# Optimization experiments

Measured on AMD Instinct MI355X. Metric: run time of the kernel, lower is better.

The kernel has to match this reference:

```python
"""One layer of a hybrid autoregressive decoder trunk.

Layer (sandwich RMSNorm around every sub-layer, macaron half-step FFNs):
  x = x + 1/2 * PostNorm(SwiGLU_1(PreNorm(x)))
  x = x +       PostNorm(Mixer(PreNorm(x)))
  x = x + 1/2 * PostNorm(SwiGLU_2(PreNorm(x)))
Mixer = parallel head groups (Hymba style) behind ONE combined input projection:
  columns [0:512)     -> multi-scale causal pooling mixer (PoolFormer style), 4 channel groups,
                         trailing windows 2/4/8/16 via cumulative sums, minus the token,
                         per-group linear map, per-channel scale
  columns [512:1280)  -> sliding-window (128) GQA with per-head attention sinks (gpt-oss style),
                         8 query heads / 2 kv heads, head_dim 64, partial rotary (first 16 dims,
                         theta 500000), computed in banded 128-query blocks
  each group output is RMS-normalised, concatenated (1024 wide) and mapped by ONE output projection.
Inputs: x (BATCH, SEQ, D_MODEL) float32, positions (BATCH, SEQ) int32, per-layer weights stacked on a
leading DEPTH axis. Output: (BATCH, SEQ, D_MODEL).
"""
import jax, jax.numpy as jnp
from jax import lax

D_MODEL = 1024
BATCH = 4
SEQ = 8192
DEPTH = 1

POOL_WINDOWS = (2, 4, 8, 16)
POOL_WIDTH = D_MODEL // 2
POOL_GROUP = POOL_WIDTH // len(POOL_WINDOWS)
HEAD_DIM = 64
N_HEADS = (D_MODEL // 2) // HEAD_DIM
N_KV_HEADS = 2
ATTN_WIDTH = N_HEADS * HEAD_DIM
KV_WIDTH = N_KV_HEADS * HEAD_DIM
WINDOW = 128
BLOCK = 128
ROPE_THETA = 500000.0
ROT_DIM = HEAD_DIM // 4
MIX_WIDTH = POOL_WIDTH + ATTN_WIDTH
IN_WIDTH = POOL_WIDTH + ATTN_WIDTH + 2 * KV_WIDTH
D_FF = 2816
EPS = 1e-6
NEG_INF = -1e30


def rms_norm(x, g):
    xf = x.astype(jnp.float32)
    y = xf * lax.rsqrt(jnp.mean(xf * xf, axis=-1, keepdims=True) + EPS)
    return (y * g.astype(jnp.float32)).astype(x.dtype)


def swiglu(h, w_gu, w_down):
    gate, up = jnp.split(h @ w_gu, 2, axis=-1)
    return (jax.nn.silu(gate) * up) @ w_down


def pool_mix(u, w_pool, pool_scale):
    B, S, C = u.shape
    uf = u.astype(jnp.float32)
    cs = jnp.concatenate([jnp.zeros((B, 1, C), jnp.float32), jnp.cumsum(uf, axis=1)], axis=1)
    t = jnp.arange(S)
    outs = []
    for g, w in enumerate(POOL_WINDOWS):
        lo, hi = g * POOL_GROUP, (g + 1) * POOL_GROUP
        start = jnp.maximum(t + 1 - w, 0)
        cnt = (t + 1 - start).astype(jnp.float32)
        csg = cs[:, :, lo:hi]
        mean = (csg[:, 1:] - csg[:, start]) / cnt[None, :, None]
        outs.append(mean - uf[:, :, lo:hi])
    d = jnp.stack(outs, axis=2).astype(u.dtype)
    y = jnp.einsum('bsgc,gcd->bsgd', d, w_pool).reshape(B, S, POOL_WIDTH)
    return y * pool_scale


def apply_partial_rope(x, cos, sin):
    half = ROT_DIM // 2
    x1, x2 = x[..., :half], x[..., half:ROT_DIM]
    rot = jnp.concatenate([x1 * cos - x2 * sin, x2 * cos + x1 * sin], axis=-1)
    return jnp.concatenate([rot, x[..., ROT_DIM:]], axis=-1)


def swa_with_sinks(q, k, v, sinks):
    B, S = q.shape[0], q.shape[1]
    nb = S // BLOCK
    G = N_HEADS // N_KV_HEADS
    qb = q.reshape(B, nb, BLOCK, N_KV_HEADS, G, HEAD_DIM)
    pad = ((0, 0), (BLOCK, 0), (0, 0), (0, 0))
    kp = jnp.pad(k, pad).reshape(B, nb + 1, BLOCK, N_KV_HEADS, HEAD_DIM)
    vp = jnp.pad(v, pad).reshape(B, nb + 1, BLOCK, N_KV_HEADS, HEAD_DIM)
    kb = jnp.concatenate([kp[:, :-1], kp[:, 1:]], axis=2)
    vb = jnp.concatenate([vp[:, :-1], vp[:, 1:]], axis=2)
    s = jnp.einsum('bnqkgd,bnjkd->bnkgqj', qb, kb,
                   preferred_element_type=jnp.float32) * (HEAD_DIM ** -0.5)
    qi = jnp.arange(BLOCK)[:, None]
    kj = jnp.arange(2 * BLOCK)[None, :]
    diff = qi + BLOCK - kj
    band = (diff >= 0) & (diff < WINDOW)
    key_abs = jnp.arange(nb)[:, None] * BLOCK - BLOCK + kj
    valid = band[None] & (key_abs >= 0)[:, None, :]
    s = jnp.where(valid[None, :, None, None], s, NEG_INF)
    sink = jnp.broadcast_to(sinks.astype(jnp.float32).reshape(1, 1, N_KV_HEADS, G, 1, 1),
                            s.shape[:-1] + (1,))
    p = jax.nn.softmax(jnp.concatenate([s, sink], axis=-1), axis=-1)[..., :-1]
    o = jnp.einsum('bnkgqj,bnjkd->bnqkgd', p.astype(v.dtype), vb)
    return o.reshape(B, S, ATTN_WIDTH)


def token_mixer(h, cos, sin, w_in, w_pool, pool_scale, sinks, g_pool, g_attn, w_out):
    B, S, _ = h.shape
    z = h @ w_in
    u = z[..., :POOL_WIDTH]
    q = z[..., POOL_WIDTH:MIX_WIDTH].reshape(B, S, N_HEADS, HEAD_DIM)
    k = z[..., MIX_WIDTH:MIX_WIDTH + KV_WIDTH].reshape(B, S, N_KV_HEADS, HEAD_DIM)
    v = z[..., MIX_WIDTH + KV_WIDTH:].reshape(B, S, N_KV_HEADS, HEAD_DIM)
    pool_out = pool_mix(u, w_pool, pool_scale)
    q = apply_partial_rope(q, cos, sin)
    k = apply_partial_rope(k, cos, sin)
    attn_out = swa_with_sinks(q, k, v, sinks)
    y = jnp.concatenate([rms_norm(pool_out, g_pool), rms_norm(attn_out, g_attn)], axis=-1)
    return y @ w_out


def setup_inputs(seed: int = 0) -> dict:
    key = jax.random.key(seed)
    ks = jax.random.split(key, 24)
    f32 = jnp.float32

    def w(k, shape, fan_in):
        return jax.random.normal(k, shape, f32) * fan_in ** -0.5

    def gain(k, n):
        return 1.0 + 0.05 * jax.random.normal(k, (DEPTH, n), f32)

    x = jax.random.normal(ks[0], (BATCH, SEQ, D_MODEL), f32)
    offset = jax.random.randint(ks[1], (BATCH, 1), 0, 4096, jnp.int32)
    positions = offset + jnp.arange(SEQ, dtype=jnp.int32)[None, :]
    return {
        "x": x,
        "positions": positions,
        "ffn1_pre": gain(ks[2], D_MODEL),
        "ffn1_w_gu": w(ks[3], (DEPTH, D_MODEL, 2 * D_FF), D_MODEL),
        "ffn1_w_down": w(ks[4], (DEPTH, D_FF, D_MODEL), D_FF),
        "ffn1_post": gain(ks[5], D_MODEL),
        "mix_pre": gain(ks[6], D_MODEL),
        "w_in": w(ks[7], (DEPTH, D_MODEL, IN_WIDTH), D_MODEL),
        "w_pool": w(ks[8], (DEPTH, len(POOL_WINDOWS), POOL_GROUP, POOL_GROUP), POOL_GROUP),
        "pool_scale": 0.5 + 0.05 * jax.random.normal(ks[9], (DEPTH, POOL_WIDTH), f32),
        "sinks": 0.5 * jax.random.normal(ks[10], (DEPTH, N_HEADS), f32),
        "g_pool": gain(ks[11], POOL_WIDTH),
        "g_attn": gain(ks[12], ATTN_WIDTH),
        "w_out": w(ks[13], (DEPTH, MIX_WIDTH, D_MODEL), MIX_WIDTH),
        "mix_post": gain(ks[14], D_MODEL),
        "ffn2_pre": gain(ks[15], D_MODEL),
        "ffn2_w_gu": w(ks[16], (DEPTH, D_MODEL, 2 * D_FF), D_MODEL),
        "ffn2_w_down": w(ks[17], (DEPTH, D_FF, D_MODEL), D_FF),
        "ffn2_post": gain(ks[18], D_MODEL),
    }


def reference(x, positions, ffn1_pre, ffn1_w_gu, ffn1_w_down, ffn1_post,
              mix_pre, w_in, w_pool, pool_scale, sinks, g_pool, g_attn, w_out, mix_post,
              ffn2_pre, ffn2_w_gu, ffn2_w_down, ffn2_post):
    inv_freq = ROPE_THETA ** (-jnp.arange(0, ROT_DIM, 2, dtype=jnp.float32) / ROT_DIM)
    ang = positions.astype(jnp.float32)[..., None] * inv_freq
    cos = jnp.cos(ang)[:, :, None, :].astype(x.dtype)
    sin = jnp.sin(ang)[:, :, None, :].astype(x.dtype)
    for l in range(DEPTH):
        h = swiglu(rms_norm(x, ffn1_pre[l]), ffn1_w_gu[l], ffn1_w_down[l])
        x = x + 0.5 * rms_norm(h, ffn1_post[l])
        h = token_mixer(rms_norm(x, mix_pre[l]), cos, sin, w_in[l], w_pool[l], pool_scale[l],
                        sinks[l], g_pool[l], g_attn[l], w_out[l])
        x = x + rms_norm(h, mix_post[l])
        h = swiglu(rms_norm(x, ffn2_pre[l]), ffn2_w_gu[l], ffn2_w_down[l])
        x = x + 0.5 * rms_norm(h, ffn2_post[l])
    return x
```

## Files before the change

### kernel.hip

```cpp
#include <hip/hip_runtime.h>
#include <hip/hip_cooperative_groups.h>
#include <cstdio>
#include <cstdint>
namespace cg = cooperative_groups;
namespace pg8 {
#define PG8_LAS __attribute__((address_space(3)))
typedef unsigned short bf16_t;
typedef short bf16x8 __attribute__((ext_vector_type(8)));
typedef float f32x4 __attribute__((ext_vector_type(4)));
typedef unsigned u32x4 __attribute__((ext_vector_type(4)));
constexpr int BM = 256, BK = 64, HALF = 128, HTB = HALF * BK * 2  , STAGE_BYTES = 8 * HTB, NXCD = 8, WGM = 8;

__host__ __device__ __forceinline__ int lds_byte(int r, int c) { const int st = (r >> 4) * 2 + (c >> 5), rr = r & 15, cc = c & 31, ob = rr * 64 + cc * 2; return st * 1024 + (ob ^ (((ob >> 9) & 1) << 5)); }
__host__ __device__ __forceinline__ void stage_rc(int b, int& R, int& C) { const int st = b / 1024, sb = b % 1024, swz = sb ^ (((sb >> 9) & 1) << 5); R = (st >> 1) * 16 + swz / 64; C = (st & 1) * 32 + (swz % 64) / 2; }
__host__ __device__ __forceinline__ int perm32(int rho) { const int n = rho >> 4, i = rho & 15; return 8 * (i >> 2) + 4 * n + (i & 3); }

struct Unit { int pm, pn; };
struct Gemm { const bf16_t* A; const bf16_t* Bt; int M, N, K; };

struct StaticOrder {
    int nM, nN, nwg, G, c;
    __host__ __device__ void init(int M, int N, int G_, int c_) { nM = M / BM; nN = N / BM; nwg = nM * nN; G = G_; c = c_; }
    __host__ __device__ bool next(int i, Unit& u) const {
        const long L = (long)i * G + c; if (L >= nwg) return false;
// ... 139 lines not shown
        PG8_WAIT_V(6); PG8_BAR;
    } else {
        PG8_STAGE(PG8_SB(0, 0), cB, voffB); PG8_STAGE(PG8_SA(0, 0), cA, voffA); PG8_STAGE(PG8_SB(0, 1), cB + hstep, voffB); PG8_STAGE(PG8_SA(0, 1), cA + hstep, voffA);
        if (wr == 1) PG8_BAR;
        PG8_WAIT_V(4); PG8_BAR;
        PG8_STAGE(PG8_SB(1, 0), cB + kstep, voffB); PG8_STAGE(PG8_SA(1, 0), cA + kstep, voffA); PG8_STAGE(PG8_SB(1, 1), cB + hstep + kstep, voffB);
        PG8_WAIT_V(6); PG8_BAR;
    }
    for (;;) {
        const bool has_next = S.next(ui + 1, nxt);
        const char* nA = has_next ? (const char*)g.A + (size_t)nxt.pm * tstep : cA; const char* nB = has_next ? (const char*)g.Bt + (size_t)nxt.pn * tstep : cB;
        for (int t = 0; t < nt; t += 2) {
            const bool last = (t == nt - 2);
            const char* a1 = cA + (size_t)(t + 1) * kstep;
            const char* a2 = last ? nA : cA + (size_t)(t + 2) * kstep; const char* b2 = last ? nB : cB + (size_t)(t + 2) * kstep;
            const char* a3 = a2 + kstep; const char* b3 = b2 + kstep;
            if (last && has_next) S.a_ready(nxt);
            if constexpr (SP2) {
            PG8_LDB(B0, 0, 0); PG8_LDB(B1, 0, 1); PG8_SCHED; PG8_LDA(At, 0, 0); PG8_STAGE(PG8_SA(1, 1), a1 + hstep, voffA);
            PG8_WAIT_V(8); PG8_WAIT_L(0); PG8_BAR; PG8_MMA(0, 0, At, B0); PG8_MMA(0, 1, At, B1); PG8_BAR; PG8_SCHED;
            PG8_LDA(At, 0, 1); PG8_STAGE(PG8_SB(0, 0), b2, voffB); PG8_STAGE(PG8_SB(0, 1), b2 + hstep, voffB); PG8_STAGE(PG8_SA(0, 0), a2, voffA);
            PG8_WAIT_V(8); PG8_WAIT_L(0); PG8_BAR; PG8_MMA(1, 0, At, B0); PG8_MMA(1, 1, At, B1); PG8_BAR; PG8_SCHED;
            PG8_LDB(B0, 1, 0); PG8_LDB(B1, 1, 1); PG8_SCHED; PG8_LDA(At, 1, 0); PG8_STAGE(PG8_SA(0, 1), a2 + hstep, voffA);
            PG8_WAIT_V(8); PG8_WAIT_L(0); PG8_BAR; PG8_MMA(0, 0, At, B0); PG8_MMA(0, 1, At, B1); PG8_BAR; PG8_SCHED;
            PG8_LDA(At, 1, 1); PG8_STAGE(PG8_SB(1, 0), b3, voffB); PG8_STAGE(PG8_SB(1, 1), b3 + hstep, voffB); PG8_STAGE(PG8_SA(1, 0), a3, voffA);
            PG8_WAIT_V(8); PG8_WAIT_L(0); PG8_BAR; PG8_MMA(1, 0, At, B0); PG8_MMA(1, 1, At, B1); PG8_BAR; PG8_SCHED;
            } else {
            PG8_LDB(B0, 0, 0); PG8_SCHED; PG8_LDA(At, 0, 0); PG8_STAGE(PG8_SA(1, 1), a1 + hstep, voffA);
            PG8_WAIT_L(8); PG8_BAR; PG8_WAIT_L(0); PG8_MMA(0, 0, At, B0); PG8_BAR; PG8_SCHED;
            PG8_LDB(B1, 0, 1); PG8_STAGE(PG8_SB(0, 0), b2, voffB);
            PG8_BAR; PG8_WAIT_L(0); PG8_MMA(0, 1, At, B1); PG8_BAR;
            PG8_LDA(At, 0, 1); PG8_STAGE(PG8_SA(0, 0), a2, voffA);
            PG8_BAR; PG8_WAIT_L(0); PG8_MMA(1, 0, At, B0); PG8_BAR; PG8_SCHED;
            PG8_STAGE(PG8_SB(0, 1), b2 + hstep, voffB);
            PG8_WAIT_V(6); PG8_BAR; PG8_MMA(1, 1, At, B1); PG8_BAR;
            PG8_LDB(B0, 1, 0); PG8_SCHED; PG8_LDA(At, 1, 0); PG8_STAGE(PG8_SA(0, 1), a2 + hstep, voffA);
            PG8_WAIT_L(8); PG8_BAR; PG8_WAIT_L(0); PG8_MMA(0, 0, At, B0); PG8_BAR; PG8_SCHED;
            PG8_LDB(B1, 1, 1); PG8_STAGE(PG8_SB(1, 0), b3, voffB);
            PG8_BAR; PG8_WAIT_L(0); PG8_MMA(0, 1, At, B1); PG8_BAR;
            PG8_LDA(At, 1, 1); PG8_STAGE(PG8_SA(1, 0), a3, voffA);
            PG8_BAR; PG8_WAIT_L(0); PG8_MMA(1, 0, At, B0); PG8_BAR; PG8_SCHED;
            PG8_STAGE(PG8_SB(1, 1), b3 + hstep, voffB);
            PG8_WAIT_V(6); PG8_BAR; PG8_MMA(1, 1, At, B1); PG8_BAR;
            }
        }
        if constexpr (ALIGN_EPI) { if (wr == 0) PG8_BAR; }
        if constexpr (!Epi::AFTER_DRAIN) { E(acc, cur, wr, wc, fr, fq); S.done(cur); }
        if (!has_next) break;
#pragma unroll
        for (int a = 0; a < 2; ++a)
#pragma unroll
            for (int b = 0; b < 2; ++b)
#pragma unroll
                for (int m = 0; m < 4; ++m)
#pragma unroll
                    for (int n = 0; n < 2; ++n) acc[a][b][m][n] = (f32x4){0.f, 0.f, 0.f, 0.f};
        cur = nxt; cA = nA; cB = nB; ++ui;
        if constexpr (ALIGN_EPI) { if (wr == 1) PG8_BAR; }
    }
    PG8_WAIT_V(0);
    if constexpr (!ALIGN_EPI) { if (wr == 0) PG8_BAR; }
    PG8_BAR;
    if constexpr (Epi::AFTER_DRAIN) { E.fused(acc, cur, wr, wc, fr, fq, lds, wid, lane); S.done(cur); }
#undef PG8_SA
#undef PG8_SB
#undef PG8_STAGE
#undef PG8_LDA
#undef PG8_LDB
#undef PG8_MMA
#undef PG8_WAIT_V
#undef PG8_WAIT_L
#undef PG8_BAR
#undef PG8_SCHED
}
}
constexpr int BATCH = 4, SEQ = 8192, D = 1024, M = BATCH * SEQ, FF = 2816, NGU = 2 * FF, NIN = 1280, NBLK = M / 128, NB_SEQ = SEQ / 128;
constexpr float EPS = 1e-6f;
constexpr float QSCALE = 0.125f * 1.4426950408889634f;
constexpr float LOG2E = 1.4426950408889634f;
constexpr int NWAVES = 8, NTHREADS = 512;
constexpr size_t MiB = 1u << 20;
constexpr size_t WS_WGU1 = 0, WS_WGU2 = 11 * MiB, WS_WD1 = 22 * MiB, WS_WD2 = 28 * MiB, WS_WIN = 34 * MiB, WS_WOUT = 37 * MiB, WS_WPOOL = 39 * MiB, WS_CS = 40 * MiB;
constexpr size_t WS_CTL = 46 * MiB, CTL_BYTES = 16384;
constexpr size_t WS_A = 48 * MiB, WS_HD = 112 * MiB, WS_H = 176 * MiB, WS_Z = 176 * MiB, WS_VT = 256 * MiB, WS_Y = 264 * MiB, WS_END = 352 * MiB;
static_assert((size_t)NGU * D * 2 <= 11 * MiB && (size_t)D * FF * 2 <= 6 * MiB && (size_t)NIN * D * 2 <= 3 * MiB && (size_t)M * 16 * 4 <= 8 * MiB, "ws map");
static_assert(WS_Z + (size_t)M * NIN * 2 <= WS_VT && WS_VT + (size_t)M * 128 * 2 <= WS_Y && WS_Y + (size_t)M * D * 2 <= WS_END && WS_H + (size_t)M * FF * 2 <= WS_END, "ws map 2");
constexpr int LDS_BYTES = 147456;
constexpr int KL_OFF = 0, KL_PITCH = 144, VL_OFF = 36864, VL_PITCH = 520, DL_OFF = 36864 + 33280, DL_PITCH = 272, SS_OFF = DL_OFF + 34816;
static_assert(SS_OFF + 16 * 128 * 4 <= 131072, "mixer LDS");
constexpr int MISC_OFF = 131072 + 320;

#define LAS __attribute__((address_space(3)))
typedef unsigned short bf16;
typedef unsigned u32x4 __attribute__((ext_vector_type(4)));
typedef unsigned u32x2 __attribute__((ext_vector_type(2)));
typedef float f32x4 __attribute__((ext_vector_type(4)));
typedef float f32x16 __attribute__((ext_vector_type(16)));
typedef short bf16x8 __attribute__((ext_vector_type(8)));
using pg8::cvtpk;
__device__ __forceinline__ float bflo(unsigned w) { return __uint_as_float(w << 16); }
__device__ __forceinline__ float bfhi(unsigned w) { return __uint_as_float(w & 0xffff0000u); }
__device__ __forceinline__ float wave_sum(float v) {
#pragma unroll
    for (int o = 1; o < 64; o <<= 1) v += __shfl_xor(v, o);
    return v;
}
__device__ __forceinline__ float half_sum32(float v) {
#pragma unroll
    for (int o = 1; o < 32; o <<= 1) v += __shfl_xor(v, o);
    return v;
}
__device__ __forceinline__ int crow(int r, int hi) { return (r & 3) + 8 * (r >> 2) + 4 * hi; }

struct Args {
    const float* x; const int* pos;
    const float *ffn1_pre, *ffn1_wgu, *ffn1_wd, *ffn1_post, *mix_pre, *w_in, *w_pool, *pool_scale, *sinks, *g_pool, *g_attn, *w_out, *mix_post, *ffn2_pre, *ffn2_wgu, *ffn2_wd, *ffn2_post;
    float* out; unsigned char* ws; int ph_lo, ph_hi;
};

__device__ __forceinline__ int dest_row(int mode, int n) {
    if (mode == 1) { return n < FF ? ((n >> 7) * 256 + (n & 127)) : ((((n - FF) >> 7) * 256) + 128 + ((n - FF) & 127)); }
    if (mode == 2) { if (n >= 512 && n < 1152) { const int d = n & 63; const int p = (d >= 4 && d < 8) ? d + 4 : ((d >= 8 && d < 12) ? d - 4 : d); return (n - d) + p; } return n; }
    return n;
}
__device__ __forceinline__ void transpose_item(const float* W, int K, int N, bf16* WT, int mode, LAS float* scr, int item, int lane) {
    const int nblk = N / 32, kb = item / nblk, nb = item % nblk, k0 = 64 * kb, n0 = 32 * nb;
#pragma unroll 8
    for (int i = 0; i < 32; ++i) { const int kk = 2 * i + (lane >> 5); scr[kk * 33 + (lane & 31)] = W[(size_t)(k0 + kk) * N + n0 + (lane & 31)]; }
    asm volatile("s_waitcnt lgkmcnt(0)" ::: "memory");
    const int c = lane & 7;
#pragma unroll
    for (int j = 0; j < 4; ++j) { const int n = (lane >> 3) + 8 * j; const LAS float* s = scr + (8 * c) * 33 + n;
        u32x4 o; o.x = cvtpk(s[0 * 33], s[1 * 33]); o.y = cvtpk(s[2 * 33], s[3 * 33]); o.z = cvtpk(s[4 * 33], s[5 * 33]); o.w = cvtpk(s[6 * 33], s[7 * 33]);
        *(u32x4*)(WT + (size_t)dest_row(mode, n0 + n) * K + k0 + 8 * c) = o; }
    asm volatile("s_waitcnt lgkmcnt(0)" ::: "memory");
}
__device__ __forceinline__ void sincos_f(float a, float& sn, float& cn) {
    const double ad = (double)a; const double q = __builtin_rint(ad * 0.63661977236758134308);
    const float r = (float)__builtin_fma(-q, 1.57079632679489661923, ad); const int qi = ((int)q) & 3;
    const float z = r * r;
    const float s = r + r * z * (-1.6666654611e-1f + z * (8.3321608736e-3f + z * (-1.9515295891e-4f)));
    const float c = 1.0f - 0.5f * z + z * z * (4.166664568298827e-2f + z * (-1.388731625493765e-3f + z * 2.443315711809948e-5f));
    sn = (qi == 0) ? s : (qi == 1) ? c : (qi == 2) ? -s : -c;
    cn = (qi == 0) ? c : (qi == 1) ? -s : (qi == 2) ? -c : s;
}
__device__ __forceinline__ float inv_freq(int i) {
    return i == 0 ? 1.0f : i == 1 ? 0.19392274474868576f : i == 2 ? 0.03760603093086393f : i == 3 ? 0.007292664737217109f : i == 4 ? 0.001414213562373095f : i == 5 ? 0.0002742481756762073f : i == 6 ? 5.318295896944988e-05f : 1.031338537721246e-05f;
}
__device__ __forceinline__ void prenorm_rows(const float* x, const float* g, bf16* a, int gw, int NGW, int lane) {
    f32x4 gv[4];
#pragma unroll
    for (int j = 0; j < 4; ++j) gv[j] = *((const f32x4*)g + lane + 64 * j);
    for (int m = gw; m < M; m += NGW) {
        const f32x4* xr = (const f32x4*)(x + (size_t)m * D) + lane; f32x4 v[4]; float s = 0.f;
#pragma unroll
        for (int j = 0; j < 4; ++j) { v[j] = xr[64 * j]; s += (v[j].x * v[j].x + v[j].y * v[j].y) + (v[j].z * v[j].z + v[j].w * v[j].w); }
        const float r = 1.0f / sqrtf(wave_sum(s) * (1.0f / D) + EPS);
        u32x2* o = (u32x2*)(a + (size_t)m * D) + lane;
#pragma unroll
        for (int j = 0; j < 4; ++j) { const f32x4 y = v[j] * r * gv[j]; u32x2 w; w.x = cvtpk(y.x, y.y); w.y = cvtpk(y.z, y.w); o[64 * j] = w; }
    }
}
template <bool HAS_A>
__device__ __forceinline__ void thin_rows(const float* xi, float* xo, const bf16* h, const float* gpost, const float* gpre, bf16* a, float coef, int gw, int NGW, int lane) {
    for (int m = gw; m < M; m += NGW) {
        const f32x4* xr = (const f32x4*)(xi + (size_t)m * D) + lane; const u32x2* hr = (const u32x2*)(h + (size_t)m * D) + lane;
        f32x4 v[4], hv[4]; float s = 0.f;
#pragma unroll
        for (int j = 0; j < 4; ++j) { v[j] = xr[64 * j]; const u32x2 w = hr[64 * j]; hv[j] = (f32x4){bflo(w.x), bfhi(w.x), bflo(w.y), bfhi(w.y)};
            s += (hv[j].x * hv[j].x + hv[j].y * hv[j].y) + (hv[j].z * hv[j].z + hv[j].w * hv[j].w); }
        const float r1 = coef / sqrtf(wave_sum(s) * (1.0f / D) + EPS);
        float s2 = 0.f;
#pragma unroll
        for (int j = 0; j < 4; ++j) { const f32x4 gp = *((const f32x4*)gpost + lane + 64 * j); v[j] = v[j] + hv[j] * r1 * gp;
            s2 += (v[j].x * v[j].x + v[j].y * v[j].y) + (v[j].z * v[j].z + v[j].w * v[j].w); }
        f32x4* xw = (f32x4*)(xo + (size_t)m * D) + lane;
#pragma unroll
        for (int j = 0; j < 4; ++j) xw[64 * j] = v[j];
        if (HAS_A) {
            const float r2 = 1.0f / sqrtf(wave_sum(s2) * (1.0f / D) + EPS);
            u32x2* o = (u32x2*)(a + (size_t)m * D) + lane;
#pragma unroll
            for (int j = 0; j < 4; ++j) { const f32x4 gq = *((const f32x4*)gpre + lane + 64 * j); const f32x4 y = v[j] * r2 * gq; u32x2 w; w.x = cvtpk(y.x, y.y); w.y = cvtpk(y.z, y.w); o[64 * j] = w; }
        }
    }
}
#define XB_TMO      128
#define XB_XCNT(j)  (256  + 64 * (j))
#define XB_XSUB(j)  (1280 + 64 * (j))
#define XB_XGEN(j)  (2304 + 64 * (j))
#define XB_TOP      3328
#define XB_TOPGEN   3392
#define XCD_BAR_WORDS 3456
#define XB_SPIN_CAP (1u << 18)

__device__ __forceinline__ unsigned xb_ld(unsigned* p)              { return __hip_atomic_load(p, __ATOMIC_RELAXED, __HIP_MEMORY_SCOPE_AGENT); }
__device__ __forceinline__ unsigned xb_add(unsigned* p, unsigned v) { return __hip_atomic_fetch_add(p, v, __ATOMIC_RELAXED, __HIP_MEMORY_SCOPE_AGENT); }
__device__ __forceinline__ unsigned xb_xcc_id() { return (unsigned)__builtin_amdgcn_s_getreg((3 << 11) | 20) & 0xFu; }
#define XB_SPIN(cond, bar) do { unsigned _sp = 0; while (cond) { __builtin_amdgcn_s_sleep(1); \
    if ((++_sp & 255u) == 0u) { if (xb_ld(&(bar)[XB_TMO])) break; if (_sp > XB_SPIN_CAP) { atomicAdd(&(bar)[XB_TMO], 1u); break; } } } } while (0)

struct XcdBarrier {
    unsigned* bar; unsigned x;
    volatile LAS unsigned* st;
};

__device__ __forceinline__ XcdBarrier xcd_barrier_post(unsigned* bar, volatile LAS unsigned* st) {
    XcdBarrier b; b.bar = bar; b.x = xb_xcc_id(); b.st = st;
    if (threadIdx.x == 0) (void)xb_add(&bar[XB_XCNT(b.x)], 1u);
    return b;
}
__device__ __forceinline__ void xcd_barrier_complete(unsigned* bar, unsigned x, unsigned& nloc, unsigned& nx) {
    const unsigned G = gridDim.x * gridDim.y * gridDim.z;
    unsigned sum, cnt, mine, sp = 0u;
    for (;;) {
        sum = 0u; cnt = 0u; mine = 0u;
#pragma unroll
        for (unsigned j = 0; j < 16; ++j) { const unsigned c = xb_ld(&bar[XB_XCNT(j)]); sum += c; cnt += (c > 0u) ? 1u : 0u; mine = (j == x) ? c : mine; }
        if (sum == G) break;
        __builtin_amdgcn_s_sleep(1);
        if ((++sp & 255u) == 0u) { if (xb_ld(&bar[XB_TMO])) break; if (sp > XB_SPIN_CAP) { atomicAdd(&bar[XB_TMO], 1u); break; } }
    }
    nloc = mine > 0u ? mine : 1u; nx = cnt > 0u ? cnt : 1u;
}

__device__ __forceinline__ void xcd_barrier(const XcdBarrier& b) {
    asm volatile("s_waitcnt vmcnt(0)" ::: "memory");
    __syncthreads();
    if (threadIdx.x == 0) {
        unsigned* bar = b.bar;
        __builtin_amdgcn_s_waitcnt(0);
        unsigned nloc = b.st[0], nx = b.st[1];
        if (nloc == 0u) { xcd_barrier_complete(bar, b.x, nloc, nx); b.st[0] = nloc; b.st[1] = nx; }
        const unsigned old = xb_add(&bar[XB_XSUB(b.x)], 1u);
        const unsigned gen = old / nloc;
        if (old + 1u == (gen + 1u) * nloc) {
            __builtin_amdgcn_fence(__ATOMIC_RELEASE, "agent");
            asm volatile("s_waitcnt vmcnt(0)" ::: "memory");
            const unsigned og = xb_add(&bar[XB_TOP], 1u);
            const unsigned tg = og / nx;
            if (og + 1u == (tg + 1u) * nx) xb_add(&bar[XB_TOPGEN], 1u);
            else XB_SPIN(xb_ld(&bar[XB_TOPGEN]) == tg, bar);
            __builtin_amdgcn_fence(__ATOMIC_ACQUIRE, "agent");
            xb_add(&bar[XB_XGEN(b.x)], 1u);
            asm volatile("s_waitcnt vmcnt(0)" ::: "memory");
        } else {
            XB_SPIN(xb_ld(&bar[XB_XGEN(b.x)]) == gen, bar);
            __builtin_amdgcn_fence(__ATOMIC_ACQUIRE, "agent");
            asm volatile("s_waitcnt vmcnt(0)" ::: "memory");
        }
    }
    __syncthreads();
}
#define MFMA32(a, b, c) __builtin_amdgcn_mfma_f32_32x32x16_bf16((a), (b), (c), 0, 0, 0)
__device__ __forceinline__ void load8(const bf16* p, float (&f)[8]) { const u32x4 w = *(const u32x4*)p;
    f[0] = bflo(w.x); f[1] = bfhi(w.x); f[2] = bflo(w.y); f[3] = bfhi(w.y); f[4] = bflo(w.z); f[5] = bfhi(w.z); f[6] = bflo(w.w); f[7] = bfhi(w.w); }

__device__ __forceinline__ void mixer_block(LAS unsigned char* lds, int blk, const bf16* Z, const bf16* Vt, const bf16* WpT, const float* pool_scale, const float* sinks,
                                            const float* g_pool, const float* g_attn, bf16* Y, int tid, int wid, int lane) {
    const int b = blk / NB_SEQ, n = blk % NB_SEQ;
    const int r32 = lane & 31, hi = lane >> 5, rg = wid & 3, ch = wid >> 2;
    LAS float* SS = (LAS float*)(lds + SS_OFF);
    const size_t rowbase = (size_t)blk * 128;
    for (int g = 0; g < 4; ++g) {
        const int w = 2 << g;
        {
            const int c8 = tid & 15, t0 = (tid >> 4) * 4;
            const bf16* ub = Z + rowbase * NIN + g * 128 + c8 * 8;
            float s[8], uv[8];
#pragma unroll
            for (int i = 0; i < 8; ++i) s[i] = 0.f;
            for (int j = t0 - w + 1; j < t0; ++j) if (n * 128 + j >= 0) { load8(ub + (ptrdiff_t)j * NIN, uv);
#pragma unroll
                for (int i = 0; i < 8; ++i) s[i] += uv[i]; }
            for (int t = t0; t < t0 + 4; ++t) {
                load8(ub + (ptrdiff_t)t * NIN, uv);
#pragma unroll
                for (int i = 0; i < 8; ++i) s[i] += uv[i];
                const int sp = n * 128 + t; const int cnt = (sp + 1 < w) ? sp + 1 : w; const float inv = 1.0f / (float)cnt;
                u32x4 o; o.x = cvtpk(s[0] * inv - uv[0], s[1] * inv - uv[1]); o.y = cvtpk(s[2] * inv - uv[2], s[3] * inv - uv[3]);
                o.z = cvtpk(s[4] * inv - uv[4], s[5] * inv - uv[5]); o.w = cvtpk(s[6] * inv - uv[6], s[7] * inv - uv[7]);
                *(LAS u32x4*)(lds + DL_OFF + t * DL_PITCH + c8 * 16) = o;
                const int jo = t - w + 1;
                if (n * 128 + jo >= 0) { load8(ub + (ptrdiff_t)jo * NIN, uv);
#pragma unroll
                    for (int i = 0; i < 8; ++i) s[i] -= uv[i]; }
            }
        }
        __syncthreads();
        {
            f32x16 a0, a1;
#pragma unroll
            for (int i = 0; i < 16; ++i) { a0[i] = 0.f; a1[i] = 0.f; }
            const bf16* wp = WpT + (size_t)g * 16384 + (size_t)(64 * ch + r32) * 128 + 8 * hi;
#pragma unroll
            for (int ks = 0; ks < 8; ++ks) {
                const bf16x8 A = *(const LAS bf16x8*)(lds + DL_OFF + (32 * rg + r32) * DL_PITCH + (16 * ks + 8 * hi) * 2);
                const bf16x8 B0 = *(const bf16x8*)(wp + 16 * ks), B1 = *(const bf16x8*)(wp + 32 * 128 + 16 * ks);
                a0 = MFMA32(A, B0, a0); a1 = MFMA32(A, B1, a1);
            }
            const int c0 = g * 128 + 64 * ch + r32;
            const float ps0 = pool_scale[c0], ps1 = pool_scale[c0 + 32];
#pragma unroll
            for (int r = 0; r < 16; ++r) { const int row = 32 * rg + crow(r, hi); const float v0 = a0[r] * ps0, v1 = a1[r] * ps1;
                const float q = half_sum32(v0 * v0 + v1 * v1);
                if (r32 == 0) SS[(g * 2 + ch) * 128 + row] = q;
                bf16* yp = Y + (rowbase + row) * D + c0; yp[0] = (bf16)(cvtpk(v0, 0.f) & 0xffffu); yp[32] = (bf16)(cvtpk(v1, 0.f) & 0xffffu); }
        }
        __syncthreads();
    }
    for (int kh = 0; kh < 2; ++kh) {
        for (int i = tid; i < 2048; i += NTHREADS) {
            const int key = i >> 3, c = i & 7; const bool valid = (n > 0) || (key >= 128);
            u32x4 v = (u32x4){0u, 0u, 0u, 0u};
            if (valid) v = *(const u32x4*)(Z + (rowbase + key - 128) * NIN + 1024 + kh * 64 + c * 8);
            *(LAS u32x4*)(lds + KL_OFF + key * KL_PITCH + c * 16) = v;
        }
        for (int i = tid; i < 2048; i += NTHREADS) {
            const int d = i >> 5, c = i & 31; const bool valid = (n > 0) || (c >= 16);
            u32x4 v = (u32x4){0u, 0u, 0u, 0u};
            if (valid) v = *(const u32x4*)(Vt + ((size_t)((b * 2 + kh) * 64 + d)) * SEQ + n * 128 - 128 + c * 8);
            LAS u32x2* dst = (LAS u32x2*)(lds + VL_OFF + d * VL_PITCH + c * 16);
            dst[0] = (u32x2){v.x, v.y}; dst[1] = (u32x2){v.z, v.w};
        }
        __syncthreads();
        for (int gi = 0; gi < 2; ++gi) {
            const int h = kh * 4 + 2 * ch + gi;
            const bf16* qp = Z + (rowbase + 32 * rg + r32) * NIN + 512 + h * 64 + 8 * hi;
            bf16x8 qr[4];
#pragma unroll
            for (int d0 = 0; d0 < 4; ++d0) qr[d0] = *(const bf16x8*)(qp + 16 * d0);
            f32x16 S[5];
#pragma unroll
            for (int t = 0; t < 5; ++t) {
#pragma unroll
                for (int i = 0; i < 16; ++i) S[t][i] = 0.f;
#pragma unroll
                for (int d0 = 0; d0 < 4; ++d0) { const bf16x8 kf = *(const LAS bf16x8*)(lds + KL_OFF + (32 * (rg + t) + r32) * KL_PITCH + (16 * d0 + 8 * hi) * 2);
                    S[t] = MFMA32(kf, qr[d0], S[t]); }
            }
            const int qi = 32 * rg + r32;
            const float sinkl = sinks[h] * LOG2E;
            float mx = sinkl;
#pragma unroll
            for (int t = 0; t < 5; ++t)
#pragma unroll
                for (int r = 0; r < 16; ++r) { const int kj = 32 * (rg + t) + crow(r, hi);
                    const bool valid = (kj > qi) && (kj <= qi + 128) && ((n > 0) || (kj >= 128));
                    const float sv = valid ? S[t][r] : -1e30f; S[t][r] = sv; mx = fmaxf(mx, sv); }
            mx = fmaxf(mx, __shfl_xor(mx, 32));
            float sum = 0.f;
#pragma unroll
            for (int t = 0; t < 5; ++t)
#pragma unroll
                for (int r = 0; r < 16; ++r) { const float p = __builtin_amdgcn_exp2f(S[t][r] - mx); S[t][r] = p; sum += p; }
            sum += __shfl_xor(sum, 32);
            sum += __builtin_amdgcn_exp2f(sinkl - mx);
            const float linv = 1.0f / sum;
            f32x16 o0, o1;
#pragma unroll
            for (int i = 0; i < 16; ++i) { o0[i] = 0.f; o1[i] = 0.f; }
#pragma unroll
            for (int t = 0; t < 5; ++t)
#pragma unroll
                for (int s = 0; s < 2; ++s) {
                    u32x4 pw; pw.x = cvtpk(S[t][8 * s + 0], S[t][8 * s + 1]); pw.y = cvtpk(S[t][8 * s + 2], S[t][8 * s + 3]); pw.z = cvtpk(S[t][8 * s + 4], S[t][8 * s + 5]); pw.w = cvtpk(S[t][8 * s + 6], S[t][8 * s + 7]);
                    const bf16x8 pa = __builtin_bit_cast(bf16x8, pw);
                    const int keyb = 32 * (rg + t) + 16 * s + 4 * hi;
                    const LAS unsigned char* vb = lds + VL_OFF + r32 * VL_PITCH + keyb * 2;
                    const u32x2 l0 = *(const LAS u32x2*)(vb), h0 = *(const LAS u32x2*)(vb + 16);
                    const u32x2 l1 = *(const LAS u32x2*)(vb + 32 * VL_PITCH), h1 = *(const LAS u32x2*)(vb + 32 * VL_PITCH + 16);
                    const bf16x8 v0 = __builtin_bit_cast(bf16x8, ((u32x4){l0.x, l0.y, h0.x, h0.y})), v1 = __builtin_bit_cast(bf16x8, ((u32x4){l1.x, l1.y, h1.x, h1.y}));
                    o0 = MFMA32(pa, v0, o0); o1 = MFMA32(pa, v1, o1);
                }
#pragma unroll
            for (int r = 0; r < 16; ++r) { const int row = 32 * rg + crow(r, hi); const float li = __shfl(linv, crow(r, hi));
                const float v0 = o0[r] * li, v1 = o1[r] * li;
                const float q = half_sum32(v0 * v0 + v1 * v1);
                if (r32 == 0) SS[(8 + h) * 128 + row] = q;
                bf16* yp = Y + (rowbase + row) * D + 512 + h * 64 + r32; yp[0] = (bf16)(cvtpk(v0, 0.f) & 0xffffu); yp[32] = (bf16)(cvtpk(v1, 0.f) & 0xffffu); }
        }
        __syncthreads();
    }
    for (int i = tid; i < 128 * 128; i += NTHREADS) {
        const int row = i >> 7, c = i & 127, col = c * 8, half = col >> 9;
        float ss = 0.f;
#pragma unroll
        for (int k = 0; k < 8; ++k) ss += SS[(half * 8 + k) * 128 + row];
        const float rs = 1.0f / sqrtf(ss * (1.0f / 512.0f) + EPS);
        const float* gp = (half ? g_attn : g_pool) + (col & 511);
        const f32x4 g0 = *(const f32x4*)gp, g1 = *(const f32x4*)(gp + 4);
        bf16* yp = Y + (rowbase + row) * D + col; float f[8]; load8(yp, f);
        u32x4 o; o.x = cvtpk(f[0] * rs * g0.x, f[1] * rs * g0.y); o.y = cvtpk(f[2] * rs * g0.z, f[3] * rs * g0.w); o.z = cvtpk(f[4] * rs * g1.x, f[5] * rs * g1.y); o.w = cvtpk(f[6] * rs * g1.z, f[7] * rs * g1.w);
        *(u32x4*)yp = o;
    }
    __syncthreads();
}
__global__ void __launch_bounds__(NTHREADS, 2) hybrid_fwd(Args args) {
    extern __shared__ __attribute__((aligned(16))) unsigned char lds_raw[];
    LAS unsigned char* lds = (LAS unsigned char*)lds_raw;
    cg::grid_group grid = cg::this_grid();
    const int tid = threadIdx.x, lane = tid & 63, wid = __builtin_amdgcn_readfirstlane(tid >> 6);
    const int G = gridDim.x, bx = blockIdx.x;
    const int vcu = (G % 8 == 0) ? (bx % 8) * (G / 8) + bx / 8 : bx;
    const int gw = vcu * NWAVES + wid, NGW = G * NWAVES;
    unsigned char* ws = args.ws;
    bf16 *Wgu1 = (bf16*)(ws + WS_WGU1), *Wgu2 = (bf16*)(ws + WS_WGU2), *Wd1 = (bf16*)(ws + WS_WD1), *Wd2 = (bf16*)(ws + WS_WD2), *Win = (bf16*)(ws + WS_WIN), *Wout = (bf16*)(ws + WS_WOUT), *WpT = (bf16*)(ws + WS_WPOOL);
    float* CS = (float*)(ws + WS_CS);
    bf16 *A = (bf16*)(ws + WS_A), *HD = (bf16*)(ws + WS_HD), *H = (bf16*)(ws + WS_H), *Z = (bf16*)(ws + WS_Z), *Vt = (bf16*)(ws + WS_VT), *Y = (bf16*)(ws + WS_Y);
    const int lo = args.ph_lo, hi = args.ph_hi;
#define IN(k) (lo <= (k) && (k) < hi)
#define SEAM(k) do { if (IN(k) && IN((k) + 1)) { if ((k) == 0) grid.sync(); else xcd_barrier(bar); } } while (0)
    if (tid < 32) ((LAS unsigned*)(lds + MISC_OFF))[tid] = 0u;
    __syncthreads();
    XcdBarrier bar; bar.bar = (unsigned*)(ws + WS_CTL); bar.x = 0; bar.st = nullptr;
    if (hi - lo > 1) bar = xcd_barrier_post((unsigned*)(ws + WS_CTL), (volatile LAS unsigned*)(lds + MISC_OFF) + 8);

    if (IN(0)) {
        LAS float* scr = (LAS float*)(lds + wid * 16384);
        constexpr int I_GU = (D / 64) * (NGU / 32), I_DN = (FF / 64) * (D / 32), I_IN = (D / 64) * (NIN / 32), I_OUT = (D / 64) * (D / 32), I_PL = 4 * 2 * 4;
        constexpr int NITEMS = 2 * I_GU + 2 * I_DN + I_IN + I_OUT + I_PL;
        for (int it = gw; it < NITEMS; it += NGW) {
            int r = it;
            if (r < I_GU) { transpose_item(args.ffn1_wgu, D, NGU, Wgu1, 1, scr, r, lane); continue; } r -= I_GU;
            if (r < I_GU) { transpose_item(args.ffn2_wgu, D, NGU, Wgu2, 1, scr, r, lane); continue; } r -= I_GU;
            if (r < I_DN) { transpose_item(args.ffn1_wd, FF, D, Wd1, 0, scr, r, lane); continue; } r -= I_DN;
            if (r < I_DN) { transpose_item(args.ffn2_wd, FF, D, Wd2, 0, scr, r, lane); continue; } r -= I_DN;
            if (r < I_IN) { transpose_item(args.w_in, D, NIN, Win, 2, scr, r, lane); continue; } r -= I_IN;
            if (r < I_OUT) { transpose_item(args.w_out, D, D, Wout, 0, scr, r, lane); continue; } r -= I_OUT;
            { const int g = r >> 3; transpose_item(args.w_pool + (size_t)g * 16384, 128, 128, WpT + (size_t)g * 16384, 0, scr, r & 7, lane); }
        }
        for (int idx = vcu * NTHREADS + tid; idx < M * 8; idx += G * NTHREADS) {
            const int row = idx >> 3, i = idx & 7; const float ang = (float)args.pos[row] * inv_freq(i);
            float sn, cn; sincos_f(ang, sn, cn); CS[(size_t)row * 16 + i] = cn; CS[(size_t)row * 16 + 8 + i] = sn;
        }
        prenorm_rows(args.x, args.ffn1_pre, A, gw, NGW, lane);
    }
    SEAM(0);
    if (IN(1)) {
        pg8::Gemm g{A, Wgu1, M, NGU, D}; pg8::StaticOrder S; S.init(M, NGU, G, bx); pg8::EpiSwiGLU E{H, FF};
        pg8::gemm_phase<pg8::EpiSwiGLU, pg8::StaticOrder, true, true>(lds, g, S, E);
    }
    SEAM(1);
    if (IN(2)) {
        pg8::Gemm g{H, Wd1, M, D, FF}; pg8::StaticOrder S; S.init(M, D, G, bx); pg8::EpiBf16<0> E{HD, D, nullptr, 0, 0, 1.f};
        pg8::gemm_phase<pg8::EpiBf16<0>, pg8::StaticOrder, true, true>(lds, g, S, E);
    }
    SEAM(2);
    if (IN(3)) thin_rows<true>(args.x, args.out, HD, args.ffn1_post, args.mix_pre, A, 0.5f, gw, NGW, lane);
    SEAM(3);
    if (IN(4)) {
        pg8::Gemm g{A, Win, M, NIN, D}; pg8::StaticOrder S; S.init(M, NIN, G, bx); pg8::EpiZ E{Z, Vt, CS, QSCALE, SEQ};
        pg8::gemm_phase<pg8::EpiZ, pg8::StaticOrder, true, true>(lds, g, S, E);
    }
    SEAM(4);
    if (IN(5)) { for (int blk = vcu; blk < NBLK; blk += G) mixer_block(lds, blk, Z, Vt, WpT, args.pool_scale, args.sinks, args.g_pool, args.g_attn, Y, tid, wid, lane); }
    SEAM(5);
    if (IN(6)) {
        pg8::Gemm g{Y, Wout, M, D, D}; pg8::StaticOrder S; S.init(M, D, G, bx); pg8::EpiBf16<0> E{HD, D, nullptr, 0, 0, 1.f};
        pg8::gemm_phase<pg8::EpiBf16<0>, pg8::StaticOrder, true, true>(lds, g, S, E);
    }
    SEAM(6);
    if (IN(7)) thin_rows<true>(args.out, args.out, HD, args.mix_post, args.ffn2_pre, A, 1.0f, gw, NGW, lane);
    SEAM(7);
    if (IN(8)) {
        pg8::Gemm g{A, Wgu2, M, NGU, D}; pg8::StaticOrder S; S.init(M, NGU, G, bx); pg8::EpiSwiGLU E{H, FF};
        pg8::gemm_phase<pg8::EpiSwiGLU, pg8::StaticOrder, true, true>(lds, g, S, E);
    }
    SEAM(8);
    if (IN(9)) {
        pg8::Gemm g{H, Wd2, M, D, FF}; pg8::StaticOrder S; S.init(M, D, G, bx); pg8::EpiBf16<0> E{HD, D, nullptr, 0, 0, 1.f};
        pg8::gemm_phase<pg8::EpiBf16<0>, pg8::StaticOrder, true, true>(lds, g, S, E);
    }
    SEAM(9);
    if (IN(10)) thin_rows<false>(args.out, args.out, HD, args.ffn2_post, nullptr, nullptr, 0.5f, gw, NGW, lane);
#undef IN
#undef SEAM
}

#ifndef MK_N_LAUNCHES
#define MK_N_LAUNCHES 1
#endif
extern "C" void kernel_launch(void* const* d_in, const int* in_sizes, int n_in, void* d_out, int out_size, void* d_ws, size_t ws_size, hipStream_t stream) {
    static int grid = 0;
    if (grid == 0) {
        if (n_in != 19 || in_sizes[0] != M * D || out_size != M * D || ws_size < WS_END) { fprintf(stderr, "kernel_launch: unexpected shapes (n_in %d, in0 %d, out %d, ws %zu)\n", n_in, n_in > 0 ? in_sizes[0] : -1, out_size, ws_size); grid = -1; return; }
        int dev = 0, cus = 0, per_cu = 0;
        if (hipGetDevice(&dev) != hipSuccess || hipDeviceGetAttribute(&cus, hipDeviceAttributeMultiprocessorCount, dev) != hipSuccess) { grid = -1; return; }
        if (hipFuncSetAttribute((const void*)hybrid_fwd, hipFuncAttributeMaxDynamicSharedMemorySize, LDS_BYTES) != hipSuccess) { fprintf(stderr, "kernel_launch: hipFuncSetAttribute failed\n"); grid = -1; return; }
        if (hipOccupancyMaxActiveBlocksPerMultiprocessor(&per_cu, (const void*)hybrid_fwd, NTHREADS, LDS_BYTES) != hipSuccess || per_cu < 1) { fprintf(stderr, "kernel_launch: occupancy query says %d\n", per_cu); per_cu = 1; }
        (void)hipGetLastError();
        grid = cus * 1;
    }
    if (grid < 0) return;
    if (hipMemsetAsync((char*)d_ws + WS_CTL, 0, CTL_BYTES, stream) != hipSuccess) { fprintf(stderr, "kernel_launch: memset failed\n"); return; }
    Args a{};
    a.x = (const float*)d_in[0]; a.pos = (const int*)d_in[1];
    a.ffn1_pre = (const float*)d_in[2]; a.ffn1_wgu = (const float*)d_in[3]; a.ffn1_wd = (const float*)d_in[4]; a.ffn1_post = (const float*)d_in[5];
    a.mix_pre = (const float*)d_in[6]; a.w_in = (const float*)d_in[7]; a.w_pool = (const float*)d_in[8]; a.pool_scale = (const float*)d_in[9]; a.sinks = (const float*)d_in[10];
    a.g_pool = (const float*)d_in[11]; a.g_attn = (const float*)d_in[12]; a.w_out = (const float*)d_in[13]; a.mix_post = (const float*)d_in[14];
    a.ffn2_pre = (const float*)d_in[15]; a.ffn2_wgu = (const float*)d_in[16]; a.ffn2_wd = (const float*)d_in[17]; a.ffn2_post = (const float*)d_in[18];
    a.out = (float*)d_out; a.ws = (unsigned char*)d_ws;
    constexpr int NPH = 11;
#if MK_N_LAUNCHES == 1
    a.ph_lo = 0; a.ph_hi = NPH;
    { void* kargs[] = {&a}; hipError_t e = hipLaunchCooperativeKernel((const void*)hybrid_fwd, dim3(grid), dim3(NTHREADS), kargs, LDS_BYTES, stream);
      if (e != hipSuccess) fprintf(stderr, "kernel_launch: cooperative launch failed: %s (grid %d)\n", hipGetErrorString(e), grid); }
#else
    for (int p = 0; p < NPH; ++p) { a.ph_lo = p; a.ph_hi = p + 1; void* kargs[] = {&a};
        hipError_t e = hipLaunchCooperativeKernel((const void*)hybrid_fwd, dim3(grid), dim3(NTHREADS), kargs, LDS_BYTES, stream);
        if (e != hipSuccess) { fprintf(stderr, "kernel_launch: launch %d failed: %s\n", p, hipGetErrorString(e)); break; } }
#endif
}
```

Baseline: 1.471 ms.

## Store residual in bf16 and stage pooling inputs in LDS in mixer

The intermediate residual stream is now kept as bf16 in a new workspace buffer instead of fp32 in the output, which roughly halves the bytes moved by the thin row-norm phases. The pooling mixer loads each channel group's input rows into an LDS tile, prefetching the next group while the current one runs, instead of issuing repeated global loads per window. Attention hoists and prefetches the Q fragments, simplifies the causal mask per tile, adds scheduling barriers, and drops one __syncthreads per pool group. Rounding the residual to bf16 adds error compared with the fp32 reference.

```diff
diff --git a/kernel.hip b/kernel.hip
--- a/kernel.hip
+++ b/kernel.hip
@@ -245,11 +245,13 @@
 constexpr size_t MiB = 1u << 20;
 constexpr size_t WS_WGU1 = 0, WS_WGU2 = 11 * MiB, WS_WD1 = 22 * MiB, WS_WD2 = 28 * MiB, WS_WIN = 34 * MiB, WS_WOUT = 37 * MiB, WS_WPOOL = 39 * MiB, WS_CS = 40 * MiB;
 constexpr size_t WS_CTL = 46 * MiB, CTL_BYTES = 16384;
-constexpr size_t WS_A = 48 * MiB, WS_HD = 112 * MiB, WS_H = 176 * MiB, WS_Z = 176 * MiB, WS_VT = 256 * MiB, WS_Y = 264 * MiB, WS_END = 352 * MiB;
+constexpr size_t WS_A = 48 * MiB, WS_HD = 112 * MiB, WS_H = 176 * MiB, WS_Z = 176 * MiB, WS_VT = 256 * MiB, WS_Y = 264 * MiB, WS_XR = 352 * MiB, WS_END = 416 * MiB;
 static_assert((size_t)NGU * D * 2 <= 11 * MiB && (size_t)D * FF * 2 <= 6 * MiB && (size_t)NIN * D * 2 <= 3 * MiB && (size_t)M * 16 * 4 <= 8 * MiB, "ws map");
-static_assert(WS_Z + (size_t)M * NIN * 2 <= WS_VT && WS_VT + (size_t)M * 128 * 2 <= WS_Y && WS_Y + (size_t)M * D * 2 <= WS_END && WS_H + (size_t)M * FF * 2 <= WS_END, "ws map 2");
+static_assert(WS_Z + (size_t)M * NIN * 2 <= WS_VT && WS_VT + (size_t)M * 128 * 2 <= WS_Y && WS_Y + (size_t)M * D * 2 <= WS_END && WS_H + (size_t)M * FF * 2 <= WS_XR && WS_XR + (size_t)M * D * 2 <= WS_END, "ws map 2");
 constexpr int LDS_BYTES = 147456;
 constexpr int KL_OFF = 0, KL_PITCH = 144, VL_OFF = 36864, VL_PITCH = 520, DL_OFF = 36864 + 33280, DL_PITCH = 272, SS_OFF = DL_OFF + 34816;
+constexpr int UL_OFF = 0, UL_PITCH = 272, UL_ROWS = 143;
+static_assert(UL_OFF + UL_ROWS * UL_PITCH <= DL_OFF, "U tile overlays K|V only");
 static_assert(SS_OFF + 16 * 128 * 4 <= 131072, "mixer LDS");
 constexpr int MISC_OFF = 131072 + 320;
 
@@ -324,22 +326,26 @@
         for (int j = 0; j < 4; ++j) { const f32x4 y = v[j] * r * gv[j]; u32x2 w; w.x = cvtpk(y.x, y.y); w.y = cvtpk(y.z, y.w); o[64 * j] = w; }
     }
 }
-template <bool HAS_A>
-__device__ __forceinline__ void thin_rows(const float* xi, float* xo, const bf16* h, const float* gpost, const float* gpre, bf16* a, float coef, int gw, int NGW, int lane) {
+template <bool HAS_A, bool XI_BF, bool XO_BF>
+__device__ __forceinline__ void thin_rows(const void* xi, void* xo, const bf16* h, const float* gpost, const float* gpre, bf16* a, float coef, int gw, int NGW, int lane) {
     for (int m = gw; m < M; m += NGW) {
-        const f32x4* xr = (const f32x4*)(xi + (size_t)m * D) + lane; const u32x2* hr = (const u32x2*)(h + (size_t)m * D) + lane;
+        const u32x2* hr = (const u32x2*)(h + (size_t)m * D) + lane;
         f32x4 v[4], hv[4]; float s = 0.f;
 #pragma unroll
-        for (int j = 0; j < 4; ++j) { v[j] = xr[64 * j]; const u32x2 w = hr[64 * j]; hv[j] = (f32x4){bflo(w.x), bfhi(w.x), bflo(w.y), bfhi(w.y)};
+        for (int j = 0; j < 4; ++j) {
+            if (XI_BF) { const u32x2 w = ((const u32x2*)((const bf16*)xi + (size_t)m * D) + lane)[64 * j]; v[j] = (f32x4){bflo(w.x), bfhi(w.x), bflo(w.y), bfhi(w.y)}; }
+            else v[j] = ((const f32x4*)((const float*)xi + (size_t)m * D) + lane)[64 * j];
+            const u32x2 w = hr[64 * j]; hv[j] = (f32x4){bflo(w.x), bfhi(w.x), bflo(w.y), bfhi(w.y)};
             s += (hv[j].x * hv[j].x + hv[j].y * hv[j].y) + (hv[j].z * hv[j].z + hv[j].w * hv[j].w); }
         const float r1 = coef / sqrtf(wave_sum(s) * (1.0f / D) + EPS);
         float s2 = 0.f;
 #pragma unroll
         for (int j = 0; j < 4; ++j) { const f32x4 gp = *((const f32x4*)gpost + lane + 64 * j); v[j] = v[j] + hv[j] * r1 * gp;
             s2 += (v[j].x * v[j].x + v[j].y * v[j].y) + (v[j].z * v[j].z + v[j].w * v[j].w); }
-        f32x4* xw = (f32x4*)(xo + (size_t)m * D) + lane;
-#pragma unroll
-        for (int j = 0; j < 4; ++j) xw[64 * j] = v[j];
+#pragma unroll
+        for (int j = 0; j < 4; ++j) {
+            if (XO_BF) { u32x2 w; w.x = cvtpk(v[j].x, v[j].y); w.y = cvtpk(v[j].z, v[j].w); ((u32x2*)((bf16*)xo + (size_t)m * D) + lane)[64 * j] = w; }
+            else ((f32x4*)((float*)xo + (size_t)m * D) + lane)[64 * j] = v[j]; }
         if (HAS_A) {
             const float r2 = 1.0f / sqrtf(wave_sum(s2) * (1.0f / D) + EPS);
             u32x2* o = (u32x2*)(a + (size_t)m * D) + lane;
@@ -425,30 +431,40 @@
     const int r32 = lane & 31, hi = lane >> 5, rg = wid & 3, ch = wid >> 2;
     LAS float* SS = (LAS float*)(lds + SS_OFF);
     const size_t rowbase = (size_t)blk * 128;
+    u32x4 pre[5];
+#define POOL_LOAD(gg) do { _Pragma("unroll") for (int k = 0; k < 5; ++k) { const int i = tid + NTHREADS * k, jr = i >> 4, c = i & 15; pre[k] = (u32x4){0u, 0u, 0u, 0u}; \
+        if (jr < UL_ROWS && n * 128 + jr - 15 >= 0) pre[k] = *(const u32x4*)(Z + (ptrdiff_t)((ptrdiff_t)rowbase + jr - 15) * NIN + (gg) * 128 + c * 8); } } while (0)
+    POOL_LOAD(0);
+#pragma unroll 1
     for (int g = 0; g < 4; ++g) {
         const int w = 2 << g;
+#pragma unroll
+        for (int k = 0; k < 5; ++k) { const int i = tid + NTHREADS * k, jr = i >> 4, c = i & 15; if (jr < UL_ROWS) *(LAS u32x4*)(lds + UL_OFF + jr * UL_PITCH + c * 16) = pre[k]; }
+        __syncthreads();
+        if (g < 3) POOL_LOAD(g + 1);
         {
             const int c8 = tid & 15, t0 = (tid >> 4) * 4;
-            const bf16* ub = Z + rowbase * NIN + g * 128 + c8 * 8;
+            const LAS unsigned char* ub = lds + UL_OFF + 15 * UL_PITCH + c8 * 16;
             float s[8], uv[8];
 #pragma unroll
             for (int i = 0; i < 8; ++i) s[i] = 0.f;
-            for (int j = t0 - w + 1; j < t0; ++j) if (n * 128 + j >= 0) { load8(ub + (ptrdiff_t)j * NIN, uv);
+#define LDU(row) do { const u32x4 w_ = *(const LAS u32x4*)(ub + (row) * UL_PITCH); uv[0] = bflo(w_.x); uv[1] = bfhi(w_.x); uv[2] = bflo(w_.y); uv[3] = bfhi(w_.y); uv[4] = bflo(w_.z); uv[5] = bfhi(w_.z); uv[6] = bflo(w_.w); uv[7] = bfhi(w_.w); } while (0)
+            for (int j = t0 - w + 1; j < t0; ++j) { LDU(j);
 #pragma unroll
                 for (int i = 0; i < 8; ++i) s[i] += uv[i]; }
-            for (int t = t0; t < t0 + 4; ++t) {
-                load8(ub + (ptrdiff_t)t * NIN, uv);
+#pragma unroll
+            for (int tt = 0; tt < 4; ++tt) { const int t = t0 + tt;
+                LDU(t);
 #pragma unroll
                 for (int i = 0; i < 8; ++i) s[i] += uv[i];
                 const int sp = n * 128 + t; const int cnt = (sp + 1 < w) ? sp + 1 : w; const float inv = 1.0f / (float)cnt;
                 u32x4 o; o.x = cvtpk(s[0] * inv - uv[0], s[1] * inv - uv[1]); o.y = cvtpk(s[2] * inv - uv[2], s[3] * inv - uv[3]);
                 o.z = cvtpk(s[4] * inv - uv[4], s[5] * inv - uv[5]); o.w = cvtpk(s[6] * inv - uv[6], s[7] * inv - uv[7]);
                 *(LAS u32x4*)(lds + DL_OFF + t * DL_PITCH + c8 * 16) = o;
-                const int jo = t - w + 1;
-                if (n * 128 + jo >= 0) { load8(ub + (ptrdiff_t)jo * NIN, uv);
-#pragma unroll
-                    for (int i = 0; i < 8; ++i) s[i] -= uv[i]; }
-            }
+                LDU(t - w + 1);
+#pragma unroll
+                for (int i = 0; i < 8; ++i) s[i] -= uv[i]; }
+#undef LDU
         }
         __syncthreads();
         {
@@ -464,21 +480,30 @@
             }
             const int c0 = g * 128 + 64 * ch + r32;
             const float ps0 = pool_scale[c0], ps1 = pool_scale[c0 + 32];
-#pragma unroll
-            for (int r = 0; r < 16; ++r) { const int row = 32 * rg + crow(r, hi); const float v0 = a0[r] * ps0, v1 = a1[r] * ps1;
+            bf16* ybase = Y + (rowbase + 32 * rg + 4 * hi) * D + c0; asm volatile("" : "+v"(ybase));
+            LAS float* ssb = SS + (g * 2 + ch) * 128 + 32 * rg + 4 * hi;
+#pragma unroll
+            for (int r = 0; r < 16; ++r) { const int ro = (r & 3) + 8 * (r >> 2); const float v0 = a0[r] * ps0, v1 = a1[r] * ps1;
                 const float q = half_sum32(v0 * v0 + v1 * v1);
-                if (r32 == 0) SS[(g * 2 + ch) * 128 + row] = q;
-                bf16* yp = Y + (rowbase + row) * D + c0; yp[0] = (bf16)(cvtpk(v0, 0.f) & 0xffffu); yp[32] = (bf16)(cvtpk(v1, 0.f) & 0xffffu); }
-        }
-        __syncthreads();
-    }
+                if (r32 == 0) ssb[ro] = q;
+                bf16* yp = ybase + ro * D; yp[0] = (bf16)(cvtpk(v0, 0.f) & 0xffffu); yp[32] = (bf16)(cvtpk(v1, 0.f) & 0xffffu); }
+        }
+    }
+#undef POOL_LOAD
+#pragma unroll 1
     for (int kh = 0; kh < 2; ++kh) {
+        const bf16* qp = Z + (rowbase + 32 * rg + r32) * NIN + 512 + (kh * 4 + 2 * ch) * 64 + 8 * hi;
+        bf16x8 qr[4];
+#pragma unroll
+        for (int d0 = 0; d0 < 4; ++d0) qr[d0] = *(const bf16x8*)(qp + 16 * d0);
+#pragma unroll
         for (int i = tid; i < 2048; i += NTHREADS) {
             const int key = i >> 3, c = i & 7; const bool valid = (n > 0) || (key >= 128);
             u32x4 v = (u32x4){0u, 0u, 0u, 0u};
             if (valid) v = *(const u32x4*)(Z + (rowbase + key - 128) * NIN + 1024 + kh * 64 + c * 8);
             *(LAS u32x4*)(lds + KL_OFF + key * KL_PITCH + c * 16) = v;
         }
+#pragma unroll
         for (int i = tid; i < 2048; i += NTHREADS) {
             const int d = i >> 5, c = i & 31; const bool valid = (n > 0) || (c >= 16);
             u32x4 v = (u32x4){0u, 0u, 0u, 0u};
@@ -487,12 +512,9 @@
             dst[0] = (u32x2){v.x, v.y}; dst[1] = (u32x2){v.z, v.w};
         }
         __syncthreads();
+#pragma unroll 1
         for (int gi = 0; gi < 2; ++gi) {
             const int h = kh * 4 + 2 * ch + gi;
-            const bf16* qp = Z + (rowbase + 32 * rg + r32) * NIN + 512 + h * 64 + 8 * hi;
-            bf16x8 qr[4];
-#pragma unroll
-            for (int d0 = 0; d0 < 4; ++d0) qr[d0] = *(const bf16x8*)(qp + 16 * d0);
             f32x16 S[5];
 #pragma unroll
             for (int t = 0; t < 5; ++t) {
@@ -501,15 +523,20 @@
 #pragma unroll
                 for (int d0 = 0; d0 < 4; ++d0) { const bf16x8 kf = *(const LAS bf16x8*)(lds + KL_OFF + (32 * (rg + t) + r32) * KL_PITCH + (16 * d0 + 8 * hi) * 2);
                     S[t] = MFMA32(kf, qr[d0], S[t]); }
+                if (t & 1) __builtin_amdgcn_sched_barrier(0);
             }
-            const int qi = 32 * rg + r32;
+            if (gi == 0) {
+#pragma unroll
+                for (int d0 = 0; d0 < 4; ++d0) qr[d0] = *(const bf16x8*)(qp + 64 + 16 * d0);
+            }
             const float sinkl = sinks[h] * LOG2E;
             float mx = sinkl;
 #pragma unroll
             for (int t = 0; t < 5; ++t)
 #pragma unroll
-                for (int r = 0; r < 16; ++r) { const int kj = 32 * (rg + t) + crow(r, hi);
-                    const bool valid = (kj > qi) && (kj <= qi + 128) && ((n > 0) || (kj >= 128));
+                for (int r = 0; r < 16; ++r) {
+                    const bool tv = (n > 0) || (rg + t >= 4);
+                    const bool valid = (t == 0) ? (tv && (crow(r, hi) > r32)) : (t == 4) ? (crow(r, hi) <= r32) : tv;
                     const float sv = valid ? S[t][r] : -1e30f; S[t][r] = sv; mx = fmaxf(mx, sv); }
             mx = fmaxf(mx, __shfl_xor(mx, 32));
             float sum = 0.f;
@@ -535,16 +562,20 @@
                     const u32x2 l1 = *(const LAS u32x2*)(vb + 32 * VL_PITCH), h1 = *(const LAS u32x2*)(vb + 32 * VL_PITCH + 16);
                     const bf16x8 v0 = __builtin_bit_cast(bf16x8, ((u32x4){l0.x, l0.y, h0.x, h0.y})), v1 = __builtin_bit_cast(bf16x8, ((u32x4){l1.x, l1.y, h1.x, h1.y}));
                     o0 = MFMA32(pa, v0, o0); o1 = MFMA32(pa, v1, o1);
+                    if (s == 1) __builtin_amdgcn_sched_barrier(0);
                 }
-#pragma unroll
-            for (int r = 0; r < 16; ++r) { const int row = 32 * rg + crow(r, hi); const float li = __shfl(linv, crow(r, hi));
+            bf16* ybase = Y + (rowbase + 32 * rg + 4 * hi) * D + 512 + h * 64 + r32; asm volatile("" : "+v"(ybase));
+            LAS float* ssb = SS + (8 + h) * 128 + 32 * rg + 4 * hi;
+#pragma unroll
+            for (int r = 0; r < 16; ++r) { const int ro = (r & 3) + 8 * (r >> 2); const float li = __shfl(linv, ro + 4 * hi);
                 const float v0 = o0[r] * li, v1 = o1[r] * li;
                 const float q = half_sum32(v0 * v0 + v1 * v1);
-                if (r32 == 0) SS[(8 + h) * 128 + row] = q;
-                bf16* yp = Y + (rowbase + row) * D + 512 + h * 64 + r32; yp[0] = (bf16)(cvtpk(v0, 0.f) & 0xffffu); yp[32] = (bf16)(cvtpk(v1, 0.f) & 0xffffu); }
+                if (r32 == 0) ssb[ro] = q;
+                bf16* yp = ybase + ro * D; yp[0] = (bf16)(cvtpk(v0, 0.f) & 0xffffu); yp[32] = (bf16)(cvtpk(v1, 0.f) & 0xffffu); }
         }
         __syncthreads();
     }
+#pragma unroll 4
     for (int i = tid; i < 128 * 128; i += NTHREADS) {
         const int row = i >> 7, c = i & 127, col = c * 8, half = col >> 9;
         float ss = 0.f;
@@ -570,7 +601,7 @@
     unsigned char* ws = args.ws;
     bf16 *Wgu1 = (bf16*)(ws + WS_WGU1), *Wgu2 = (bf16*)(ws + WS_WGU2), *Wd1 = (bf16*)(ws + WS_WD1), *Wd2 = (bf16*)(ws + WS_WD2), *Win = (bf16*)(ws + WS_WIN), *Wout = (bf16*)(ws + WS_WOUT), *WpT = (bf16*)(ws + WS_WPOOL);
     float* CS = (float*)(ws + WS_CS);
-    bf16 *A = (bf16*)(ws + WS_A), *HD = (bf16*)(ws + WS_HD), *H = (bf16*)(ws + WS_H), *Z = (bf16*)(ws + WS_Z), *Vt = (bf16*)(ws + WS_VT), *Y = (bf16*)(ws + WS_Y);
+    bf16 *A = (bf16*)(ws + WS_A), *HD = (bf16*)(ws + WS_HD), *H = (bf16*)(ws + WS_H), *Z = (bf16*)(ws + WS_Z), *Vt = (bf16*)(ws + WS_VT), *Y = (bf16*)(ws + WS_Y), *XR = (bf16*)(ws + WS_XR);
     const int lo = args.ph_lo, hi = args.ph_hi;
 #define IN(k) (lo <= (k) && (k) < hi)
 #define SEAM(k) do { if (IN(k) && IN((k) + 1)) { if ((k) == 0) grid.sync(); else xcd_barrier(bar); } } while (0)
@@ -610,7 +641,7 @@
         pg8::gemm_phase<pg8::EpiBf16<0>, pg8::StaticOrder, true, true>(lds, g, S, E);
     }
     SEAM(2);
-    if (IN(3)) thin_rows<true>(args.x, args.out, HD, args.ffn1_post, args.mix_pre, A, 0.5f, gw, NGW, lane);
+    if (IN(3)) thin_rows<true, false, true>(args.x, XR, HD, args.ffn1_post, args.mix_pre, A, 0.5f, gw, NGW, lane);
     SEAM(3);
     if (IN(4)) {
         pg8::Gemm g{A, Win, M, NIN, D}; pg8::StaticOrder S; S.init(M, NIN, G, bx); pg8::EpiZ E{Z, Vt, CS, QSCALE, SEQ};
@@ -624,7 +655,7 @@
         pg8::gemm_phase<pg8::EpiBf16<0>, pg8::StaticOrder, true, true>(lds, g, S, E);
     }
     SEAM(6);
-    if (IN(7)) thin_rows<true>(args.out, args.out, HD, args.mix_post, args.ffn2_pre, A, 1.0f, gw, NGW, lane);
+    if (IN(7)) thin_rows<true, true, true>(XR, XR, HD, args.mix_post, args.ffn2_pre, A, 1.0f, gw, NGW, lane);
     SEAM(7);
     if (IN(8)) {
         pg8::Gemm g{A, Wgu2, M, NGU, D}; pg8::StaticOrder S; S.init(M, NGU, G, bx); pg8::EpiSwiGLU E{H, FF};
@@ -636,7 +667,7 @@
         pg8::gemm_phase<pg8::EpiBf16<0>, pg8::StaticOrder, true, true>(lds, g, S, E);
     }
     SEAM(9);
-    if (IN(10)) thin_rows<false>(args.out, args.out, HD, args.ffn2_post, nullptr, nullptr, 0.5f, gw, NGW, lane);
+    if (IN(10)) thin_rows<false, true, false>(XR, args.out, HD, args.ffn2_post, nullptr, nullptr, 0.5f, gw, NGW, lane);
 #undef IN
 #undef SEAM
 }
```

New measurement: 1.433 ms. 1.03x faster.
